# Kernel optimization log

Hardware: AMD Instinct MI355X
Metric: run time of the kernel (lower is better)

Reference implementation:

```python
import math
import jax, jax.numpy as jnp
from jax import lax


D_MODEL = 1024
BATCH = 8
SEQ = 8192
DEPTH = 2

GRID_W = 64
CTX_LEN = 256
N_BRANCH = 4
BR_WIDTH = 256
MLA_HEADS = 4
MLA_NOPE = 64
MLA_ROPE = 32
MLA_V = 64
MLA_Q_LORA = 256
MLA_KV_LORA = 128
GMLP_GROUPS = 4
GMLP_CHUNK = 128
DIFF_HEADS = 4
DIFF_D = 32
DN_HEADS = 4
DN_DK = 64
DN_DV = 64
DN_CONV = 3
DN_CHUNK = 64

Q_BLOCK = 128
ROPE_BASE = 10000.0
LN_EPS = 1e-6
DEEPNORM_ALPHA = (2 * DEPTH) ** 0.25
DEEPNORM_BETA = (8 * DEPTH) ** -0.25

MLA_COLS = MLA_Q_LORA + MLA_KV_LORA + MLA_ROPE
GMLP_COLS = 2 * BR_WIDTH
DIFF_COLS = 3 * DIFF_HEADS * 2 * DIFF_D
DN_COLS = 3 * BR_WIDTH + 4 * DN_HEADS
GATE_COLS = N_BRANCH * BR_WIDTH
IN_COLS = MLA_COLS + GMLP_COLS + DIFF_COLS + DN_COLS + GATE_COLS
IN_SPLITS = [MLA_COLS, MLA_COLS + GMLP_COLS, MLA_COLS + GMLP_COLS + DIFF_COLS,
             MLA_COLS + GMLP_COLS + DIFF_COLS + DN_COLS]


def layer_norm(x):
    xf = x.astype(jnp.float32)
    mu = jnp.mean(xf, -1, keepdims=True)
    var = jnp.mean(jnp.square(xf - mu), -1, keepdims=True)
    return ((xf - mu) * lax.rsqrt(var + LN_EPS)).astype(x.dtype)


def rms_norm(x, g):
    xf = x.astype(jnp.float32)
    return (xf * lax.rsqrt(jnp.mean(xf * xf, -1, keepdims=True) + LN_EPS)).astype(x.dtype) * g


def l2_normalize(x):
    xf = x.astype(jnp.float32)
    return (xf * lax.rsqrt(jnp.sum(xf * xf, -1, keepdims=True) + LN_EPS)).astype(x.dtype)


def axial_angles(n, rot_dim):
    rows = n // GRID_W
    row = jnp.repeat(jnp.arange(rows, dtype=jnp.float32), GRID_W)
    col = jnp.tile(jnp.arange(GRID_W, dtype=jnp.float32), rows)
    axis_dim = rot_dim // 2
    inv_freq = ROPE_BASE ** (-jnp.arange(0, axis_dim, 2, dtype=jnp.float32) / axis_dim)
    return row[:, None] * inv_freq, col[:, None] * inv_freq


def rope_1d(x, ang):
    cos = jnp.cos(ang)[None, :, None, :].astype(x.dtype)
    sin = jnp.sin(ang)[None, :, None, :].astype(x.dtype)
    x1, x2 = jnp.split(x, 2, axis=-1)
    return jnp.concatenate([x1 * cos - x2 * sin, x2 * cos + x1 * sin], -1)


def rope_2d(x, angles):
    ang_row, ang_col = angles
    xr, xc = jnp.split(x, 2, axis=-1)
    return jnp.concatenate([rope_1d(xr, ang_row), rope_1d(xc, ang_col)], -1)


def sweep_query_blocks(fn, *qs):
    b, t = qs[0].shape[:2]
    nb = t // Q_BLOCK
    blocks = tuple(jnp.swapaxes(q.reshape(b, nb, Q_BLOCK, *q.shape[2:]), 0, 1) for q in qs)
    out = lax.map(lambda blk: fn(*blk), blocks)
    return jnp.swapaxes(out, 0, 1).reshape(b, t, *out.shape[3:])


def softmax_probs(q, k, scale):
    s = jnp.einsum('bqhd,bkhd->bhqk', q, k).astype(jnp.float32) * scale
    return jax.nn.softmax(s, axis=-1)


def mla_project(p, q_norm, w_uq, kv_norm, w_ukv, angles):
    b, t = p.shape[:2]
    cq, ckv, kr = jnp.split(p, [MLA_Q_LORA, MLA_Q_LORA + MLA_KV_LORA], -1)
    q = (rms_norm(cq, q_norm) @ w_uq).reshape(b, t, MLA_HEADS, MLA_NOPE + MLA_ROPE)
    q_nope, q_rope = jnp.split(q, [MLA_NOPE], -1)
    kv = (rms_norm(ckv, kv_norm) @ w_ukv).reshape(b, t, MLA_HEADS, MLA_NOPE + MLA_V)
    k_nope, v = jnp.split(kv, [MLA_NOPE], -1)
    kr = kr[:, :, None, :]
    if angles is not None:
        q_rope = rope_2d(q_rope, angles)
        kr = rope_2d(kr, angles)
    q = jnp.concatenate([q_nope, q_rope], -1)
    k = jnp.concatenate([k_nope, jnp.broadcast_to(kr, (b, t, MLA_HEADS, MLA_ROPE))], -1)
    return q, k, v


def mla_branch(px, pc, angles, q_norm, w_uq, kv_norm, w_ukv, need_ctx):
    b, t = px.shape[:2]
    qx, kx, vx = mla_project(px, q_norm, w_uq, kv_norm, w_ukv, angles)
    qc, kc, vc = mla_project(pc, q_norm, w_uq, kv_norm, w_ukv, None)
    scale = (MLA_NOPE + MLA_ROPE) ** -0.5

    def attend(k, v):
        def block(qb):
            p = softmax_probs(qb, k, scale).astype(v.dtype)
            return jnp.einsum('bhqk,bkhd->bqhd', p, v)
        return block

    k_all = jnp.concatenate([kx, kc], 1)
    v_all = jnp.concatenate([vx, vc], 1)
    yx = sweep_query_blocks(attend(k_all, v_all), qx).reshape(b, t, BR_WIDTH)
    yc = sweep_query_blocks(attend(kc, vc), qc).reshape(b, pc.shape[1], BR_WIDTH) if need_ctx else None
    return yx, yc


def gmlp_branch(p, ln_g, w_s, b_s):
    b, t = p.shape[:2]
    z = jax.nn.gelu(p)
    u, v = jnp.split(z, 2, -1)
    v = layer_norm(v) * ln_g
    v = v.reshape(b, t // GMLP_CHUNK, GMLP_CHUNK, GMLP_GROUPS, BR_WIDTH // GMLP_GROUPS)
    v = jnp.einsum('gpq,bnqgc->bnpgc', w_s, v) + b_s.T[:, :, None]
    return u * v.reshape(b, t, BR_WIDTH)


def diff_project(p, angles):
    b, t = p.shape[:2]
    q, k, v = jnp.split(p, [2 * DIFF_HEADS * DIFF_D, 4 * DIFF_HEADS * DIFF_D], -1)
    q = q.reshape(b, t, DIFF_HEADS, 2, DIFF_D)
    k = k.reshape(b, t, DIFF_HEADS, 2, DIFF_D)
    q1, q2, k1, k2 = q[..., 0, :], q[..., 1, :], k[..., 0, :], k[..., 1, :]
    if angles is not None:
        q1, q2, k1, k2 = (rope_2d(a, angles) for a in (q1, q2, k1, k2))
    return q1, q2, k1, k2, v.reshape(b, t, DIFF_HEADS, 2 * DIFF_D)


def diff_branch(px, pc, angles, lq1, lk1, lq2, lk2, norm_g, lam_init, need_ctx):
    b, t = px.shape[:2]
    lam = (jnp.exp(jnp.sum((lq1 * lk1).astype(jnp.float32)))
           - jnp.exp(jnp.sum((lq2 * lk2).astype(jnp.float32))) + lam_init)
    scale = DIFF_D ** -0.5
    q1x, q2x, k1x, k2x, vx = diff_project(px, angles)
    q1c, q2c, k1c, k2c, vc = diff_project(pc, None)

    def attend(k1, k2, v):
        def block(q1b, q2b):
            p = softmax_probs(q1b, k1, scale) - lam * softmax_probs(q2b, k2, scale)
            return jnp.einsum('bhqk,bkhd->bqhd', p.astype(v.dtype), v)
        return block

    def finish(o):
        return (rms_norm(o, norm_g) * (1.0 - lam_init)).reshape(o.shape[0], o.shape[1], BR_WIDTH)

    k1_all = jnp.concatenate([k1x, k1c], 1)
    k2_all = jnp.concatenate([k2x, k2c], 1)
    v_all = jnp.concatenate([vx, vc], 1)
    yx = finish(sweep_query_blocks(attend(k1_all, k2_all, v_all), q1x, q2x))
    yc = finish(sweep_query_blocks(attend(k1c, k2c, vc), q1c, q2c)) if need_ctx else None
    return yx, yc


def short_conv(x, w):
    t = x.shape[1]
    pad = DN_CONV // 2
    xp = jnp.pad(x, ((0, 0), (pad, pad), (0, 0)))
    y = xp[:, 0:t] * w[0]
    for i in range(1, DN_CONV):
        y = y + xp[:, i:i + t] * w[i]
    return y


def dn_prep(p, conv_w, a_log, dt_bias):
    b, t = p.shape[:2]
    qkv, a, bb = jnp.split(p, [3 * BR_WIDTH, 3 * BR_WIDTH + 2 * DN_HEADS], -1)
    qkv = jax.nn.silu(short_conv(qkv, conv_w))
    q, k, v = jnp.split(qkv, 3, -1)
    q = l2_normalize(q.reshape(b, t, DN_HEADS, DN_DK)) * (DN_DK ** -0.5)
    k = l2_normalize(k.reshape(b, t, DN_HEADS, DN_DK))
    v = v.reshape(b, t, DN_HEADS, DN_DV)
    a = a.reshape(b, t, 2, DN_HEADS).astype(jnp.float32)
    bb = bb.reshape(b, t, 2, DN_HEADS).astype(jnp.float32)
    g = -jnp.exp(a_log.astype(jnp.float32)) * jax.nn.softplus(a + dt_bias.astype(jnp.float32))
    beta = jax.nn.sigmoid(bb)
    return q, k, v, g, beta


def gated_delta_chunked(q, k, v, g, beta, s0):
    b, t, h, _ = q.shape
    dv = v.shape[-1]
    n = t // DN_CHUNK

    def chunked(a):
        a = a.astype(jnp.float32).reshape(b, n, DN_CHUNK, h, *a.shape[3:])
        return jnp.moveaxis(a, (1, 3), (0, 2))

    qc, kc, vc, gc, bc = chunked(q), chunked(k), chunked(v), chunked(g), chunked(beta)
    gam = jnp.cumsum(gc, -1)
    idx = jnp.arange(DN_CHUNK)
    incl = idx[:, None] >= idx[None, :]
    strict = idx[:, None] > idx[None, :]
    decay = jnp.exp(jnp.where(incl, gam[..., :, None] - gam[..., None, :], -jnp.inf))
    kb = kc * bc[..., None]
    a_mat = jnp.where(strict, jnp.einsum('nbhid,nbhjd->nbhij', kb, kc) * decay, 0.0)
    m = a_mat + jnp.eye(DN_CHUNK, dtype=jnp.float32)
    u = lax.linalg.triangular_solve(m, vc * bc[..., None], left_side=True, lower=True, unit_diagonal=True)
    w = lax.linalg.triangular_solve(m, kb * jnp.exp(gam)[..., None], left_side=True, lower=True,
                                    unit_diagonal=True)
    qk = jnp.where(incl, jnp.einsum('nbhid,nbhjd->nbhij', qc, kc) * decay, 0.0)
    q_dec = qc * jnp.exp(gam)[..., None]
    k_dec = kc * jnp.exp(gam[..., -1:] - gam)[..., None]
    last = jnp.exp(gam[..., -1])

    def step(s, xs):
        u_i, w_i, qk_i, qd_i, kd_i, last_i = xs
        v_new = u_i - jnp.einsum('bhcd,bhde->bhce', w_i, s)
        o_i = jnp.einsum('bhcd,bhde->bhce', qd_i, s) + jnp.einsum('bhij,bhje->bhie', qk_i, v_new)
        s = s * last_i[..., None, None] + jnp.einsum('bhcd,bhce->bhde', kd_i, v_new)
        return s, o_i

    s, o = lax.scan(step, s0.astype(jnp.float32), (u, w, qk, q_dec, k_dec, last))
    o = jnp.moveaxis(o, (0, 2), (1, 3)).reshape(b, t, h, dv)
    return o, s


def run_direction(q, k, v, g, beta, s0, d):
    if d == 0:
        return gated_delta_chunked(q, k, v, g[:, :, 0], beta[:, :, 0], s0)
    fl = lambda a: jnp.flip(a, 1)
    o, s = gated_delta_chunked(fl(q), fl(k), fl(v), fl(g[:, :, 1]), fl(beta[:, :, 1]), s0)
    return fl(o), s


def deltanet_branch(px, pc, conv_w, a_log, dt_bias, norm_g, need_ctx):
    b, t = px.shape[:2]
    qx, kx, vx, gx, bx = dn_prep(px, conv_w, a_log, dt_bias)
    qc, kc, vc, gcx, bcx = dn_prep(pc, conv_w, a_log, dt_bias)
    s0 = jnp.zeros((b, DN_HEADS, DN_DK, DN_DV), jnp.float32)
    oc_f, sc_f = run_direction(qc, kc, vc, gcx, bcx, s0, 0)
    oc_b, sc_b = run_direction(qc, kc, vc, gcx, bcx, s0, 1)
    ox_f, _ = run_direction(qx, kx, vx, gx, bx, sc_f, 0)
    ox_b, _ = run_direction(qx, kx, vx, gx, bx, sc_b, 1)

    def finish(o):
        return rms_norm(o.astype(px.dtype), norm_g).reshape(o.shape[0], o.shape[1], BR_WIDTH)

# ... rest of the reference not shown
```

## Files before the change

### kernel.hip

```cpp
#include <hip/hip_runtime.h>
#include <hip/hip_cooperative_groups.h>
#include <cstdio>
#include <cstdint>
namespace cg = cooperative_groups;
#ifndef EXP_ATTN2
#define EXP_ATTN2 0
#endif
#ifndef EXP_SCAN2
#define EXP_SCAN2 0
#endif
#ifndef EXP_DNL2
#define EXP_DNL2 0
#endif
#ifndef EXP_SYNC
#define EXP_SYNC 0
#endif
#ifndef EXP_WIN2
#define EXP_WIN2 0
#endif
#ifndef EXP_ROWS2
#define EXP_ROWS2 0
#endif
#ifndef EXP_GATE2
#define EXP_GATE2 0
// ... 234 lines not shown
constexpr size_t WS_Y = WS_PG + 4 * UB;
constexpr size_t WS_CQN = WS_Y + 4 * UB;
constexpr size_t WS_CKVN = WS_CQN + UB;
constexpr size_t WS_Q = WS_CKVN + UB;
constexpr size_t WS_KV = WS_Q + 2 * UB;
constexpr size_t WS_KR = WS_KV + 2 * UB;
constexpr size_t WS_DQ = WS_KR + UB;
constexpr size_t WS_DK = WS_DQ + UB;
constexpr size_t WS_DV = WS_DK + UB;
constexpr size_t WS_GB = WS_DV + UB;
constexpr size_t WS_GB_BETA = WS_GB + (size_t)RH * 8 * 4;
constexpr size_t WS_GB_LAST = WS_GB_BETA + (size_t)RH * 8 * 4;
constexpr size_t WS_DW = WS_GB + UB;
constexpr size_t WS_DUT = WS_DW + 2 * UB;
constexpr size_t WS_DQK = WS_DUT + 2 * UB;
constexpr size_t WS_DQD = WS_DQK + 2 * UB;
constexpr size_t WS_DKDT = WS_DQD + 2 * UB;
constexpr size_t WS_OF = WS_DKDT + 2 * UB;
constexpr size_t WS_OB = WS_OF + UB;
constexpr size_t WS_BI = WS_OB + UB;
constexpr size_t WS_ACC = WS_BI + 4 * UB;
constexpr size_t WS_END = WS_ACC + 4 * UB;
static_assert(WS_END <= 1024 * MiB, "workspace map");
static_assert(WS_GB_LAST + 2 * NCH * 4 * 4 <= WS_DW, "GB region");

struct Params { const GAS float* in[28]; GAS float* out; GAS unsigned char* ws; };
struct HostParams { const float* in[28]; float* out; unsigned char* ws; };
enum { I_X = 0, I_C, I_CTX, I_CCTX, I_WMOD, I_BMOD, I_WIN, I_QNORM, I_WUQ, I_KVNORM, I_WUKV, I_GLNG, I_GWS, I_GBS, I_LQ1, I_LK1, I_LQ2, I_LK2, I_DNORM,
       I_CONVW, I_ALOG, I_DTB, I_DNNORM, I_WGATE, I_WBR, I_WOUT, I_LNG, I_LNB };

constexpr int LDS_BYTES = 140 * 1024;

__device__ __forceinline__ float bf2f(unsigned short h) { return __uint_as_float((unsigned)h << 16); }
__device__ __forceinline__ unsigned short f2bf(float f) { unsigned u = __float_as_uint(f); return (unsigned short)((u + 0x7fffu + ((u >> 16) & 1u)) >> 16); }
__device__ __forceinline__ unsigned pk2(float lo, float hi) { return (unsigned)f2bf(lo) | ((unsigned)f2bf(hi) << 16); }
__device__ __forceinline__ float lo2f(unsigned w) { return __uint_as_float(w << 16); }
__device__ __forceinline__ float hi2f(unsigned w) { return __uint_as_float(w & 0xffff0000u); }
__device__ __forceinline__ float shx(float v, int lane, int m) { return __int_as_float(__builtin_amdgcn_ds_bpermute((lane ^ m) << 2, __float_as_int(v))); }
template <int CTRL> __device__ __forceinline__ float dppf(float v) { return __int_as_float(__builtin_amdgcn_update_dpp(0, __float_as_int(v), CTRL, 0xf, 0xf, true)); }
__device__ __forceinline__ float gsum16(float v, int lane) { v += dppf<0xB1>(v); v += dppf<0x4E>(v); v += dppf<0x141>(v); v += dppf<0x140>(v); return v; }
__device__ __forceinline__ float wsum(float v, int lane) { v = gsum16(v, lane); v += shx(v, lane, 16); v += shx(v, lane, 32); return v; }
__device__ __forceinline__ float siluf(float x) { return x / (1.0f + __expf(-x)); }
__device__ __forceinline__ float sigmf(float x) { return 1.0f / (1.0f + __expf(-x)); }
__device__ __forceinline__ float gelu_tanh(float x) { const float u = 0.7978845608028654f * (x + 0.044715f * x * x * x); const float e = __expf(2.0f * u); const float th = 1.0f - 2.0f / (1.0f + e); return 0.5f * x * (1.0f + th); }

struct RowInfo { int b; int t; bool isctx; };
__device__ __forceinline__ RowInfo row_info(int hf, int r) {
    RowInfo ri;
    if (r < RX) { ri.b = hf * HB + (r >> 13); ri.t = r & (SEQ - 1); ri.isctx = false; }
    else { const int rc = r - RX; ri.b = hf * HB + (rc >> 8); ri.t = rc & (CL - 1); ri.isctx = true; }
    return ri;
}
__device__ __forceinline__ const GAS float* row_src(const LAS Params& P, int l, const RowInfo& ri) {
    if (!ri.isctx) return (l == 0 ? P.in[I_X] : P.out) + ((size_t)ri.b * SEQ + ri.t) * DM;
    return (l == 0 ? P.in[I_CTX] : (const GAS float*)(P.ws + WS_CTX1)) + ((size_t)ri.b * CL + ri.t) * DM;
}
__device__ __forceinline__ GAS float* row_dst(const LAS Params& P, const RowInfo& ri) {
    if (!ri.isctx) return P.out + ((size_t)ri.b * SEQ + ri.t) * DM;
    return (GAS float*)(P.ws + WS_CTX1) + ((size_t)ri.b * CL + ri.t) * DM;
}

__device__ __forceinline__ int win_src_col(int np) {
    if (np < 416) return np;
    if (np < 432) return 2464 + (np - 416);
    if (np < 512) return -1;
    if (np < 1024) return 416 + (np - 512);
    if (np < 1792) return 928 + (np - 1024);
    if (np < 2560) return 1696 + (np - 1792);
    return 2480 + (np - 2560);
}
__device__ __forceinline__ void transpose_tile(const GAS float* src, int N, int K, GAS bf16_t* dst, int n0, int k0, int kind, int nlim, LAS float* sc, int tid) {
#pragma unroll
    for (int i = 0; i < 8; ++i) {
        const int kk = (tid >> 6) + 8 * i, nn = tid & 63, np = n0 + nn;
        int scol = np; if (kind == 0) scol = win_src_col(np); else if (kind == 2 && np >= nlim) scol = -1;
        sc[nn * 65 + kk] = scol >= 0 ? src[(size_t)(k0 + kk) * N + scol] : 0.f;
    }
// ... 110 lines not shown
        const int row0 = u.pm * 256 + wr * 64 + fr, col0 = colt + wc * 32 + 8 * fq;
#pragma unroll
        for (int ai = 0; ai < 2; ++ai)
#pragma unroll
            for (int m = 0; m < 4; ++m) { GAS bf16_t* rowp = base + (size_t)(row0 + ai * 128 + m * 16) * ldc + col0;
#pragma unroll
                for (int bj = 0; bj < 2; ++bj) { const f32x4 v0 = acc[ai][bj][m][0], v1 = acc[ai][bj][m][1]; u32x4 w;
                    w.x = cvt_pk_bf16(v0[0], v0[1]); w.y = cvt_pk_bf16(v0[2], v0[3]); w.z = cvt_pk_bf16(v1[0], v1[1]); w.w = cvt_pk_bf16(v1[2], v1[3]);
                    *(GAS u32x4*)(rowp + bj * 128) = w; } }
    }
};
struct EpiPlain {
    static constexpr bool PERM = true, AFTER_DRAIN = false;
    GAS bf16_t* O; int ldc;
    __device__ __forceinline__ void operator()(const f32x4 (&acc)[2][2][4][2], const Unit& u, int wr, int wc, int fr, int fq) const {
        { const int t_ = otid(); wr = t_ >> 8; wc = (t_ >> 6) & 3; fr = t_ & 15; fq = (t_ >> 4) & 3; }
        const int row0 = u.pm * 256 + wr * 64 + fr, col0 = u.pn * 256 + wc * 32 + 8 * fq;
#pragma unroll
        for (int ai = 0; ai < 2; ++ai)
#pragma unroll
            for (int m = 0; m < 4; ++m) { GAS bf16_t* rowp = O + (size_t)(row0 + ai * 128 + m * 16) * ldc + col0;
#pragma unroll
                for (int bj = 0; bj < 2; ++bj) { const f32x4 v0 = acc[ai][bj][m][0], v1 = acc[ai][bj][m][1]; u32x4 w;
                    w.x = cvt_pk_bf16(v0[0], v0[1]); w.y = cvt_pk_bf16(v0[2], v0[3]); w.z = cvt_pk_bf16(v1[0], v1[1]); w.w = cvt_pk_bf16(v1[2], v1[3]);
                    *(GAS u32x4*)(rowp + bj * 128) = w; } }
    }
};
struct EpiGate {
    static constexpr bool PERM = true, AFTER_DRAIN = false;
    const GAS bf16_t* BI; GAS bf16_t* ACC; int first;
    __device__ __forceinline__ void operator()(const f32x4 (&acc)[2][2][4][2], const Unit& u, int wr, int wc, int fr, int fq) const {
        { const int t_ = otid(); wr = t_ >> 8; wc = (t_ >> 6) & 3; fr = t_ & 15; fq = (t_ >> 4) & 3; }
        const int row0 = u.pm * 256 + wr * 64 + fr, col0 = u.pn * 256 + wc * 32 + 8 * fq;
#pragma unroll
        for (int ai = 0; ai < 2; ++ai)
#pragma unroll
            for (int m = 0; m < 4; ++m) { const size_t off = (size_t)(row0 + ai * 128 + m * 16) * DM + col0;
#pragma unroll
                for (int bj = 0; bj < 2; ++bj) { const f32x4 v0 = acc[ai][bj][m][0], v1 = acc[ai][bj][m][1];
                    const u32x4 bw = *(const GAS u32x4*)(BI + off + bj * 128);
                    u32x4 aw = (u32x4){0u, 0u, 0u, 0u}; if (!first) aw = *(const GAS u32x4*)(ACC + off + bj * 128);
                    float o[8];
                    o[0] = lo2f(aw.x) + sigmf(v0[0]) * lo2f(bw.x); o[1] = hi2f(aw.x) + sigmf(v0[1]) * hi2f(bw.x);
                    o[2] = lo2f(aw.y) + sigmf(v0[2]) * lo2f(bw.y); o[3] = hi2f(aw.y) + sigmf(v0[3]) * hi2f(bw.y);
                    o[4] = lo2f(aw.z) + sigmf(v1[0]) * lo2f(bw.z); o[5] = hi2f(aw.z) + sigmf(v1[1]) * hi2f(bw.z);
                    o[6] = lo2f(aw.w) + sigmf(v1[2]) * lo2f(bw.w); o[7] = hi2f(aw.w) + sigmf(v1[3]) * hi2f(bw.w);
                    u32x4 w; w.x = cvt_pk_bf16(o[0], o[1]); w.y = cvt_pk_bf16(o[2], o[3]); w.z = cvt_pk_bf16(o[4], o[5]); w.w = cvt_pk_bf16(o[6], o[7]);
                    *(GAS u32x4*)(ACC + off + bj * 128) = w; } }
    }
};
struct EpiOut {
    static constexpr bool PERM = true, AFTER_DRAIN = false;
    const GAS float* xsrc; const GAS float* csrc; GAS float* xdst; GAS float* cdst; const GAS float* mod; int hf;
    __device__ __forceinline__ void operator()(const f32x4 (&acc)[2][2][4][2], const Unit& u, int wr, int wc, int fr, int fq) const {
        { const int t_ = otid(); wr = t_ >> 8; wc = (t_ >> 6) & 3; fr = t_ & 15; fq = (t_ >> 4) & 3; }
        const int row0 = u.pm * 256 + wr * 64 + fr, col0 = u.pn * 256 + wc * 32 + 8 * fq;
#pragma unroll
        for (int ai = 0; ai < 2; ++ai)
#pragma unroll
            for (int m = 0; m < 4; ++m) { const int r = row0 + ai * 128 + m * 16; const RowInfo ri = row_info(hf, r);
                const size_t ro = ri.isctx ? ((size_t)ri.b * CL + ri.t) * DM : ((size_t)ri.b * SEQ + ri.t) * DM;
                const GAS float* xs = (ri.isctx ? csrc : xsrc) + ro; GAS float* xd = (ri.isctx ? cdst : xdst) + ro;
                const GAS float* gt = mod + (size_t)(ri.isctx ? 8 : ri.b) * 3072 + 2048;
#pragma unroll
                for (int bj = 0; bj < 2; ++bj)
#pragma unroll
                    for (int n = 0; n < 2; ++n) { const int cc = col0 + bj * 128 + 4 * n;
                        const f32x4 xv = *(const GAS f32x4*)(xs + cc), g = *(const GAS f32x4*)(gt + cc);
                        const f32x4 z = xv * DN_ALPHA + g * acc[ai][bj][m][n];
                        *(GAS f32x4*)(xd + cc) = z; } }
    }
};

struct PrepRow { u32x2 cq; unsigned ckv; unsigned short kr, a, bb; u32x2 pk; u32x2 pd[3][3]; };
__device__ __forceinline__ void prep_load(const LAS Params& P, int hf, int r, int lane, PrepRow& w) {
    const GAS bf16_t* pa = (const GAS bf16_t*)(P.ws + WS_PA) + (size_t)r * 512; const RowInfo ri = row_info(hf, r);
    w.cq = *(const GAS u32x2*)(pa + 4 * lane); w.ckv = *(const GAS unsigned*)(pa + 256 + 2 * lane); w.kr = pa[384 + (lane & 31)]; w.a = pa[416 + (lane & 7)]; w.bb = pa[424 + (lane & 7)];
    w.pk = *(const GAS u32x2*)((const GAS bf16_t*)(P.ws + WS_PC) + (size_t)r * 768 + 256 + 4 * lane);
    const int seqlen = ri.isctx ? CL : SEQ; const int rp = ri.t > 0 ? r - 1 : r, rn = ri.t < seqlen - 1 ? r + 1 : r;
    const GAS bf16_t* PD = (const GAS bf16_t*)(P.ws + WS_PD);
#pragma unroll
    for (int sec = 0; sec < 3; ++sec) { const int cb = sec * 256 + 4 * lane;
        w.pd[sec][0] = *(const GAS u32x2*)(PD + (size_t)rp * 768 + cb); w.pd[sec][1] = *(const GAS u32x2*)(PD + (size_t)r * 768 + cb); w.pd[sec][2] = *(const GAS u32x2*)(PD + (size_t)rn * 768 + cb); }
}
__device__ __forceinline__ void phase_prep_rows(const LAS Params& P, int l, int hf, bool do_rope = true) {
    const int lane = otid() & 63, gw = obid() * 8 + (otid() >> 6), gs = ogrid() * 8;
    GAS bf16_t* PC = (GAS bf16_t*)(P.ws + WS_PC);
    GAS bf16_t* CQN = (GAS bf16_t*)(P.ws + WS_CQN); GAS bf16_t* CKVN = (GAS bf16_t*)(P.ws + WS_CKVN); GAS bf16_t* KR = (GAS bf16_t*)(P.ws + WS_KR);
    GAS bf16_t* DQ = (GAS bf16_t*)(P.ws + WS_DQ); GAS bf16_t* DK = (GAS bf16_t*)(P.ws + WS_DK); GAS bf16_t* DV = (GAS bf16_t*)(P.ws + WS_DV);
    GAS float* GG = (GAS float*)(P.ws + WS_GB); GAS float* BETA = (GAS float*)(P.ws + WS_GB_BETA);
    const GAS float* RC_ = (const GAS float*)(P.ws + WS_ROPE); const GAS float* RS_ = RC_ + SEQ * 16;
    if (gw >= RH) return;
    PrepRow cur, nxt; prep_load(P, hf, gw, lane, cur);
    for (int r = gw; r < RH; r += gs) {
        const RowInfo ri = row_info(hf, r);
        prep_load(P, hf, r + gs < RH ? r + gs : r, lane, nxt);
        { const u32x2 w = cur.cq; const float a0 = lo2f(w.x), a1 = hi2f(w.x), a2 = lo2f(w.y), a3 = hi2f(w.y);
          const float rs = rsqrtf(wsum(a0 * a0 + a1 * a1 + a2 * a2 + a3 * a3, lane) * (1.0f / 256.0f) + LN_EPS);
          const f32x4 g = *(const GAS f32x4*)(P.in[I_QNORM] + l * 256 + 4 * lane);
          u32x2 o; o.x = pk2(a0 * rs * g[0], a1 * rs * g[1]); o.y = pk2(a2 * rs * g[2], a3 * rs * g[3]);
          *(GAS u32x2*)(CQN + (size_t)r * 256 + 4 * lane) = o; }
        { const unsigned w = cur.ckv; const float a0 = lo2f(w), a1 = hi2f(w);
          const float rs = rsqrtf(wsum(a0 * a0 + a1 * a1, lane) * (1.0f / 128.0f) + LN_EPS);
// ... 59 lines not shown
        f32x4 acc[16];
#pragma unroll
        for (int nt = 0; nt < 16; ++nt) acc[nt] = (f32x4){0.f, 0.f, 0.f, 0.f};
#pragma unroll
        for (int gg = 0; gg < 4; ++gg) { bf16x8 af[4];
#pragma unroll
            for (int s = 0; s < 4; ++s) af[s] = *(const GAS bf16x8*)(WS_ + ((size_t)gg * 128 + 16 * wid + (lane & 15)) * 128 + 32 * s + 8 * (lane >> 4));
#pragma unroll
            for (int n4 = 0; n4 < 4; ++n4) { const int nt = gg * 4 + n4;
#pragma unroll
                for (int s = 0; s < 4; ++s) { const bf16x8 bfr = *(const LAS bf16x8*)(VT + (16 * nt + (lane & 15)) * VP + 32 * s + 8 * (lane >> 4));
                    acc[nt] = __builtin_amdgcn_mfma_f32_16x16x32_bf16(bfr, af[s], acc[nt], 0, 0, 0); } } }
#pragma unroll
        for (int nt = 0; nt < 16; ++nt) { const int gg = nt >> 2, c0 = 16 * nt + 4 * (lane >> 4), p = 16 * wid + (lane & 15); const size_t row = (size_t)(r0 + p);
            const float bs = P.in[I_GBS][((size_t)l * 4 + gg) * 128 + p];
            const u32x2 uw = *(const GAS u32x2*)(PB + row * 512 + c0), gw2 = *(const GAS u32x2*)(PG + row * 1024 + 256 + c0);
            const float o0 = gelu_tanh(lo2f(uw.x)) * (acc[nt][0] + bs) * siluf(lo2f(gw2.x)), o1 = gelu_tanh(hi2f(uw.x)) * (acc[nt][1] + bs) * siluf(hi2f(gw2.x));
            const float o2 = gelu_tanh(lo2f(uw.y)) * (acc[nt][2] + bs) * siluf(lo2f(gw2.y)), o3 = gelu_tanh(hi2f(uw.y)) * (acc[nt][3] + bs) * siluf(hi2f(gw2.y));
            u32x2 ow; ow.x = pk2(o0, o1); ow.y = pk2(o2, o3); *(GAS u32x2*)(Y1 + row * 256 + c0) = ow; }
        __syncthreads();
    }
}

__device__ __forceinline__ int dn_perm(int x) { return (x & 32) + 8 * ((x >> 2) & 3) + 4 * ((x >> 4) & 1) + (x & 3); }
__device__ __forceinline__ void phase_dn_local(const LAS Params& P, int hf, LAS unsigned char* lds) {
    const int tid = otid(), lane = tid & 63, wid = __builtin_amdgcn_readfirstlane(tid >> 6);
    constexpr int BP = 72, AP = 68;
    constexpr int OFF_T = 0, SZ_T = 3 * 64 * BP * 2, OFF_A = 2 * SZ_T, SZ_A = 64 * AP * 4, OFF_X = OFF_A + 2 * SZ_A, OFF_G = OFF_X + 64 * 128 * 4, SZ_G = 3 * 64 * 4;
    static_assert(OFF_G + 2 * SZ_G <= 140 * 1024 - 1024, "dn_local LDS map");
    LAS float* sX = (LAS float*)(lds + OFF_X);
    const GAS bf16_t* DQ = (const GAS bf16_t*)(P.ws + WS_DQ); const GAS bf16_t* DK = (const GAS bf16_t*)(P.ws + WS_DK); const GAS bf16_t* DV = (const GAS bf16_t*)(P.ws + WS_DV);
    const GAS float* GG = (const GAS float*)(P.ws + WS_GB); const GAS float* BETA = (const GAS float*)(P.ws + WS_GB_BETA); GAS float* LAST = (GAS float*)(P.ws + WS_GB_LAST);
    const int ntask = (NCH * 8 - obid() + ogrid() - 1) / ogrid();
#define DNL_S1(task_, bs_) do { const int ch = (task_) >> 3, h = ((task_) >> 1) & 3, d = (task_) & 1, rc0 = ch * 64, u = tid - 128; \
        LAS bf16_t* tb = (LAS bf16_t*)(lds + OFF_T + (bs_) * SZ_T); LAS float* sg = (LAS float*)(lds + OFF_G + (bs_) * SZ_G); \
        _Pragma("unroll") for (int k = 0; k < 4; ++k) { const int c = u + 384 * k, ten = c >> 9, rem = c & 511, i = rem >> 3, c8 = (rem & 7) * 8; \
            const size_t off = (size_t)(rc0 + (d ? 63 - i : i)) * 256 + h * 64 + c8; const GAS bf16_t* src = ten == 0 ? DQ : (ten == 1 ? DK : DV); \
            *(LAS u32x4*)(tb + ten * 64 * BP + i * BP + c8) = *(const GAS u32x4*)(src + off); } \
        if (wid == 2) { const size_t row = (size_t)(rc0 + (d ? 63 - lane : lane)); float g = GG[row * 8 + d * 4 + h]; \
            _Pragma("unroll") for (int o = 1; o < 64; o <<= 1) { const float tt = __int_as_float(__builtin_amdgcn_ds_bpermute(((lane - o) & 63) << 2, __float_as_int(g))); if (lane >= o) g += tt; } \
            sg[lane] = g; sg[64 + lane] = BETA[row * 8 + d * 4 + h]; sg[128 + lane] = __expf(g); \
            if (lane == 63) LAST[(d * NCH + ch) * 4 + h] = __expf(g); } } while (0)
#define DNL_S2(task_, bs_) do { const int ch = (task_) >> 3, h = ((task_) >> 1) & 3, d = (task_) & 1, u = tid - 128; const size_t tile = ((size_t)(d * NCH + ch) * 4 + h) * 4096; \
        GAS bf16_t* QKt = (GAS bf16_t*)(P.ws + WS_DQK) + tile; GAS bf16_t* QDt = (GAS bf16_t*)(P.ws + WS_DQD) + tile; GAS bf16_t* KDTt = (GAS bf16_t*)(P.ws + WS_DKDT) + tile; \
        const LAS bf16_t* sqb = (const LAS bf16_t*)(lds + OFF_T + (bs_) * SZ_T); const LAS bf16_t* skb = sqb + 64 * BP; \
        LAS float* sAT = (LAS float*)(lds + OFF_A + (bs_) * SZ_A); const LAS float* sgam = (const LAS float*)(lds + OFF_G + (bs_) * SZ_G); const LAS float* sbeta = sgam + 64; const LAS float* seg = sgam + 128; \
        for (int job = wid - 2; job < 26; job += 6) { \
            const bool iskk = job < 10; int mt, nt; \
            if (iskk) { const int q = job; mt = q < 1 ? 0 : (q < 3 ? 1 : (q < 6 ? 2 : 3)); nt = q - (mt * (mt + 1)) / 2; } else { const int q = job - 10; mt = q >> 2; nt = q & 3; } \
            f32x4 acc = (f32x4){0.f, 0.f, 0.f, 0.f}; \
            if (mt >= nt) { \
                const LAS bf16_t* ab = (iskk ? skb : sqb) + (16 * mt + (lane & 15)) * BP + 8 * (lane >> 4); const LAS bf16_t* bb = skb + (16 * nt + (lane & 15)) * BP + 8 * (lane >> 4); \
                _Pragma("unroll") for (int s2 = 0; s2 < 2; ++s2) { const bf16x8 fa = *(const LAS bf16x8*)(ab + 32 * s2), fb = *(const LAS bf16x8*)(bb + 32 * s2); \
                    acc = iskk ? __builtin_amdgcn_mfma_f32_16x16x32_bf16(fa, fb, acc, 0, 0, 0) : __builtin_amdgcn_mfma_f32_16x16x32_bf16(fb, fa, acc, 0, 0, 0); } } \
            if (iskk) { const int j = 16 * nt + (lane & 15); const float gj = sgam[j]; \
                _Pragma("unroll") for (int rg = 0; rg < 4; ++rg) { const int i = 16 * mt + 4 * (lane >> 4) + rg; const float dec = j < i ? __expf(sgam[i] - gj) : 0.f; \
                    sAT[j * AP + i] = sbeta[i] * acc[rg] * dec; } } \
            else { const int i = 16 * mt + (lane & 15), jb = 16 * nt + 4 * (lane >> 4); const float gi = sgam[i]; float qv[4];        \
                _Pragma("unroll") for (int rg = 0; rg < 4; ++rg) { const int j = jb + rg; qv[rg] = j <= i ? acc[rg] * __expf(gi - sgam[j]) : 0.f; } \
                u32x2 w2; w2.x = pk2(qv[0], qv[1]); w2.y = pk2(qv[2], qv[3]); *(GAS u32x2*)(QKt + i * 64 + dn_perm(jb)) = w2; } } \
        for (int it = u; it < 512; it += 384) { const int i = it >> 3, j0 = (it & 7) * 8; const int p0 = dn_perm(j0); const float egi = seg[i]; \
          const u32x4 qw = *(const LAS u32x4*)(sqb + i * BP + j0); \
          u32x2 x0, x1; x0.x = pk2(lo2f(qw.x) * egi, hi2f(qw.x) * egi); x0.y = pk2(lo2f(qw.y) * egi, hi2f(qw.y) * egi); x1.x = pk2(lo2f(qw.z) * egi, hi2f(qw.z) * egi); x1.y = pk2(lo2f(qw.w) * egi, hi2f(qw.w) * egi); \
          *(GAS u32x2*)(QDt + i * 64 + p0) = x0; *(GAS u32x2*)(QDt + i * 64 + p0 + 8) = x1; \
          const int dk = i; const float gl = sgam[63]; float kd[8]; \
          _Pragma("unroll") for (int jj = 0; jj < 8; ++jj) kd[jj] = bf2f(skb[(j0 + jj) * BP + dk]) * __expf(gl - sgam[j0 + jj]); \
          u32x2 y0, y1; y0.x = pk2(kd[0], kd[1]); y0.y = pk2(kd[2], kd[3]); y1.x = pk2(kd[4], kd[5]); y1.y = pk2(kd[6], kd[7]); \
          *(GAS u32x2*)(KDTt + dk * 64 + p0) = y0; *(GAS u32x2*)(KDTt + dk * 64 + p0 + 8) = y1; } } while (0)
    if (ntask > 0) { if (wid >= 2) DNL_S1(obid(), 0); __syncthreads(); if (wid >= 2) DNL_S2(obid(), 0); __syncthreads(); }
    for (int n = 0; n < ntask; ++n) {
        const int task = obid() + n * ogrid(), cur = n & 1, nxt = cur ^ 1; const bool has_next = n + 1 < ntask; const int tnext = task + ogrid();
        if (wid < 2) {
            const LAS bf16_t* skb = (const LAS bf16_t*)(lds + OFF_T + cur * SZ_T) + 64 * BP; const LAS bf16_t* svb = skb + 64 * BP;
            const LAS float* sAT = (const LAS float*)(lds + OFF_A + cur * SZ_A); const LAS float* sbeta = (const LAS float*)(lds + OFF_G + cur * SZ_G) + 64; const LAS float* seg = sbeta + 64;
            const int col = tid & 63; const bool isw = tid >= 64;
#pragma unroll 1
            for (int b = 0; b < 4; ++b) {
                if (b == 2) __syncthreads();
                float acc[16];
#pragma unroll
                for (int r = 0; r < 16; ++r) { const int i = 16 * b + r; acc[r] = isw ? bf2f(skb[i * BP + col]) * sbeta[i] * seg[i] : bf2f(svb[i * BP + col]) * sbeta[i]; }
#pragma unroll 8
                for (int j = 0; j < 16 * b; ++j) { const float xj = sX[j * 128 + tid];
#pragma unroll
                    for (int r4 = 0; r4 < 4; ++r4) { const f32x4 av = *(const LAS f32x4*)(sAT + j * AP + 16 * b + 4 * r4);
                        acc[4 * r4] -= av[0] * xj; acc[4 * r4 + 1] -= av[1] * xj; acc[4 * r4 + 2] -= av[2] * xj; acc[4 * r4 + 3] -= av[3] * xj; } }
                f32x4 tv[16][4];
#pragma unroll
                for (int jj = 0; jj < 16; ++jj)
#pragma unroll
                    for (int r4 = jj / 4; r4 < 4; ++r4) tv[jj][r4] = *(const LAS f32x4*)(sAT + (16 * b + jj) * AP + 16 * b + 4 * r4);
#pragma unroll
                for (int jj = 0; jj < 16; ++jj) { const float x = acc[jj]; sX[(16 * b + jj) * 128 + tid] = x;
#pragma unroll
                    for (int r4 = jj / 4; r4 < 4; ++r4) {
#pragma unroll
                        for (int e2 = 0; e2 < 4; ++e2) if (4 * r4 + e2 > jj) acc[4 * r4 + e2] -= tv[jj][r4][e2] * x; } }
            }
        } else {
            if (has_next) DNL_S1(tnext, nxt);
            __syncthreads();
            if (has_next) DNL_S2(tnext, nxt);
        }
        __syncthreads();
        { const int ch = task >> 3, h = (task >> 1) & 3, d = task & 1; const size_t tile = ((size_t)(d * NCH + ch) * 4 + h) * 4096;
          GAS bf16_t* Wt = (GAS bf16_t*)(P.ws + WS_DW) + tile; GAS bf16_t* UTt = (GAS bf16_t*)(P.ws + WS_DUT) + tile;
          const int i = tid >> 3, c8 = (tid & 7) * 8;
          u32x4 w; w.x = pk2(sX[(c8) * 128 + i], sX[(c8 + 1) * 128 + i]); w.y = pk2(sX[(c8 + 2) * 128 + i], sX[(c8 + 3) * 128 + i]);
          w.z = pk2(sX[(c8 + 4) * 128 + i], sX[(c8 + 5) * 128 + i]); w.w = pk2(sX[(c8 + 6) * 128 + i], sX[(c8 + 7) * 128 + i]);
          *(GAS u32x4*)(UTt + i * 64 + c8) = w;
          const LAS float* xr = sX + i * 128 + 64 + c8; const int p0 = dn_perm(c8);
          u32x2 y0, y1; y0.x = pk2(xr[0], xr[1]); y0.y = pk2(xr[2], xr[3]); y1.x = pk2(xr[4], xr[5]); y1.y = pk2(xr[6], xr[7]);
          *(GAS u32x2*)(Wt + i * 64 + p0) = y0; *(GAS u32x2*)(Wt + i * 64 + p0 + 8) = y1; }
        __syncthreads();
    }
#undef DNL_S1
#undef DNL_S2
}

__device__ __forceinline__ bf16x8 pack_b(const f32x4& a, const f32x4& b) {
    union { u32x4 u; bf16x8 v; } t; t.u.x = pk2(a[0], a[1]); t.u.y = pk2(a[2], a[3]); t.u.z = pk2(b[0], b[1]); t.u.w = pk2(b[2], b[3]); return t.v; }
__device__ __forceinline__ int scan_chunk(int step, int bl, int d) { return step < 4 ? (RX >> 6) + bl * 4 + (d ? 3 - step : step) : bl * 128 + (d ? 127 - (step - 4) : (step - 4)); }
__device__ __forceinline__ void dn_scan_wg(const LAS Params& P, LAS unsigned char* lds, int chain) {
    const int tid = otid(), lane = tid & 63, wid = __builtin_amdgcn_readfirstlane(tid >> 6);
    const int d = chain & 1, h = (chain >> 1) & 3, bl = chain >> 3;
    constexpr int STG = 40960;
    const GAS unsigned char* arr0 = P.ws + WS_DW;
    const GAS float* LAST = (const GAS float*)(P.ws + WS_GB_LAST);
    GAS bf16_t* O = (GAS bf16_t*)(P.ws + (d ? WS_OB : WS_OF));
#define SCAN_ISSUE(step_) do { const int ch_ = scan_chunk((step_), bl, d); const size_t tb_ = (((size_t)(d * NCH + ch_) * 4 + h) * 4096) * 2; const int so_ = ((step_) % 3) * STG; \
// ... 441 lines not shown
```

Baseline: 10.45 ms.

## Widen DeltaNet triangular solve, prefetch epilogue loads, use hardware rcp/bf16 conversion

Several unrelated changes. Sigmoid, SiLU and GELU now use the hardware reciprocal instruction, and float-to-bf16 packing uses the compiler's vector conversion. The gate and output GEMM epilogues are software-pipelined so the next row group's global loads are issued before the current group is computed. The DeltaNet triangular-solve stage moves from 2 to 4 waves, with each column split across lane pairs that exchange values via DPP, and the prefetch waves drop from 6 to 4. The rcp intrinsic slightly lowers precision, and the output epilogue now assumes every row in a tile shares the same batch and context status.

```diff
diff --git a/kernel.hip b/kernel.hip
--- a/kernel.hip
+++ b/kernel.hip
@@ -290,17 +290,18 @@
 constexpr int LDS_BYTES = 140 * 1024;
 
 __device__ __forceinline__ float bf2f(unsigned short h) { return __uint_as_float((unsigned)h << 16); }
-__device__ __forceinline__ unsigned short f2bf(float f) { unsigned u = __float_as_uint(f); return (unsigned short)((u + 0x7fffu + ((u >> 16) & 1u)) >> 16); }
-__device__ __forceinline__ unsigned pk2(float lo, float hi) { return (unsigned)f2bf(lo) | ((unsigned)f2bf(hi) << 16); }
+typedef __bf16 bf16x2_t __attribute__((ext_vector_type(2)));
+__device__ __forceinline__ unsigned pk2(float lo, float hi) { const f32x2v v = {lo, hi}; const bf16x2_t b = __builtin_convertvector(v, bf16x2_t); return __builtin_bit_cast(unsigned, b); }
+__device__ __forceinline__ unsigned short f2bf(float f) { return (unsigned short)(pk2(f, f) & 0xffffu); }
 __device__ __forceinline__ float lo2f(unsigned w) { return __uint_as_float(w << 16); }
 __device__ __forceinline__ float hi2f(unsigned w) { return __uint_as_float(w & 0xffff0000u); }
 __device__ __forceinline__ float shx(float v, int lane, int m) { return __int_as_float(__builtin_amdgcn_ds_bpermute((lane ^ m) << 2, __float_as_int(v))); }
 template <int CTRL> __device__ __forceinline__ float dppf(float v) { return __int_as_float(__builtin_amdgcn_update_dpp(0, __float_as_int(v), CTRL, 0xf, 0xf, true)); }
 __device__ __forceinline__ float gsum16(float v, int lane) { v += dppf<0xB1>(v); v += dppf<0x4E>(v); v += dppf<0x141>(v); v += dppf<0x140>(v); return v; }
 __device__ __forceinline__ float wsum(float v, int lane) { v = gsum16(v, lane); v += shx(v, lane, 16); v += shx(v, lane, 32); return v; }
-__device__ __forceinline__ float siluf(float x) { return x / (1.0f + __expf(-x)); }
-__device__ __forceinline__ float sigmf(float x) { return 1.0f / (1.0f + __expf(-x)); }
-__device__ __forceinline__ float gelu_tanh(float x) { const float u = 0.7978845608028654f * (x + 0.044715f * x * x * x); const float e = __expf(2.0f * u); const float th = 1.0f - 2.0f / (1.0f + e); return 0.5f * x * (1.0f + th); }
+__device__ __forceinline__ float siluf(float x) { return x * __builtin_amdgcn_rcpf(1.0f + __expf(-x)); }
+__device__ __forceinline__ float sigmf(float x) { return __builtin_amdgcn_rcpf(1.0f + __expf(-x)); }
+__device__ __forceinline__ float gelu_tanh(float x) { const float u = 0.7978845608028654f * (x + 0.044715f * x * x * x); const float e = __expf(2.0f * u); const float th = 1.0f - 2.0f * __builtin_amdgcn_rcpf(1.0f + e); return 0.5f * x * (1.0f + th); }
 
 struct RowInfo { int b; int t; bool isctx; };
 __device__ __forceinline__ RowInfo row_info(int hf, int r) {
@@ -477,21 +478,25 @@
     __device__ __forceinline__ void operator()(const f32x4 (&acc)[2][2][4][2], const Unit& u, int wr, int wc, int fr, int fq) const {
         { const int t_ = otid(); wr = t_ >> 8; wc = (t_ >> 6) & 3; fr = t_ & 15; fq = (t_ >> 4) & 3; }
         const int row0 = u.pm * 256 + wr * 64 + fr, col0 = u.pn * 256 + wc * 32 + 8 * fq;
-#pragma unroll
-        for (int ai = 0; ai < 2; ++ai)
-#pragma unroll
-            for (int m = 0; m < 4; ++m) { const size_t off = (size_t)(row0 + ai * 128 + m * 16) * DM + col0;
-#pragma unroll
-                for (int bj = 0; bj < 2; ++bj) { const f32x4 v0 = acc[ai][bj][m][0], v1 = acc[ai][bj][m][1];
-                    const u32x4 bw = *(const GAS u32x4*)(BI + off + bj * 128);
-                    u32x4 aw = (u32x4){0u, 0u, 0u, 0u}; if (!first) aw = *(const GAS u32x4*)(ACC + off + bj * 128);
-                    float o[8];
-                    o[0] = lo2f(aw.x) + sigmf(v0[0]) * lo2f(bw.x); o[1] = hi2f(aw.x) + sigmf(v0[1]) * hi2f(bw.x);
-                    o[2] = lo2f(aw.y) + sigmf(v0[2]) * lo2f(bw.y); o[3] = hi2f(aw.y) + sigmf(v0[3]) * hi2f(bw.y);
-                    o[4] = lo2f(aw.z) + sigmf(v1[0]) * lo2f(bw.z); o[5] = hi2f(aw.z) + sigmf(v1[1]) * hi2f(bw.z);
-                    o[6] = lo2f(aw.w) + sigmf(v1[2]) * lo2f(bw.w); o[7] = hi2f(aw.w) + sigmf(v1[3]) * hi2f(bw.w);
-                    u32x4 w; w.x = cvt_pk_bf16(o[0], o[1]); w.y = cvt_pk_bf16(o[2], o[3]); w.z = cvt_pk_bf16(o[4], o[5]); w.w = cvt_pk_bf16(o[6], o[7]);
-                    *(GAS u32x4*)(ACC + off + bj * 128) = w; } }
+        u32x4 bw[2][2], aw[2][2];
+#define EG_LOAD(g_, s_) do { const size_t off_ = (size_t)(row0 + ((g_) >> 2) * 128 + ((g_) & 3) * 16) * DM + col0; \
+            bw[s_][0] = *(const GAS u32x4*)(BI + off_); bw[s_][1] = *(const GAS u32x4*)(BI + off_ + 128); \
+            if (!first) { aw[s_][0] = *(const GAS u32x4*)(ACC + off_); aw[s_][1] = *(const GAS u32x4*)(ACC + off_ + 128); } else { aw[s_][0] = (u32x4){0u, 0u, 0u, 0u}; aw[s_][1] = (u32x4){0u, 0u, 0u, 0u}; } } while (0)
+        EG_LOAD(0, 0);
+#pragma unroll
+        for (int g = 0; g < 8; ++g) { const int ai = g >> 2, m = g & 3, s = g & 1;
+            if (g + 1 < 8) { if (s == 0) EG_LOAD(g + 1, 1); else EG_LOAD(g + 1, 0); }
+            const size_t off = (size_t)(row0 + ai * 128 + m * 16) * DM + col0;
+#pragma unroll
+            for (int bj = 0; bj < 2; ++bj) { const f32x4 v0 = acc[ai][bj][m][0], v1 = acc[ai][bj][m][1]; const u32x4 b4 = bw[s][bj], a4 = aw[s][bj];
+                float o[8];
+                o[0] = lo2f(a4.x) + sigmf(v0[0]) * lo2f(b4.x); o[1] = hi2f(a4.x) + sigmf(v0[1]) * hi2f(b4.x);
+                o[2] = lo2f(a4.y) + sigmf(v0[2]) * lo2f(b4.y); o[3] = hi2f(a4.y) + sigmf(v0[3]) * hi2f(b4.y);
+                o[4] = lo2f(a4.z) + sigmf(v1[0]) * lo2f(b4.z); o[5] = hi2f(a4.z) + sigmf(v1[1]) * hi2f(b4.z);
+                o[6] = lo2f(a4.w) + sigmf(v1[2]) * lo2f(b4.w); o[7] = hi2f(a4.w) + sigmf(v1[3]) * hi2f(b4.w);
+                u32x4 w; w.x = cvt_pk_bf16(o[0], o[1]); w.y = cvt_pk_bf16(o[2], o[3]); w.z = cvt_pk_bf16(o[4], o[5]); w.w = cvt_pk_bf16(o[6], o[7]);
+                *(GAS u32x4*)(ACC + off + bj * 128) = w; } }
+#undef EG_LOAD
     }
 };
 struct EpiOut {
@@ -500,20 +505,28 @@
     __device__ __forceinline__ void operator()(const f32x4 (&acc)[2][2][4][2], const Unit& u, int wr, int wc, int fr, int fq) const {
         { const int t_ = otid(); wr = t_ >> 8; wc = (t_ >> 6) & 3; fr = t_ & 15; fq = (t_ >> 4) & 3; }
         const int row0 = u.pm * 256 + wr * 64 + fr, col0 = u.pn * 256 + wc * 32 + 8 * fq;
-#pragma unroll
-        for (int ai = 0; ai < 2; ++ai)
-#pragma unroll
-            for (int m = 0; m < 4; ++m) { const int r = row0 + ai * 128 + m * 16; const RowInfo ri = row_info(hf, r);
-                const size_t ro = ri.isctx ? ((size_t)ri.b * CL + ri.t) * DM : ((size_t)ri.b * SEQ + ri.t) * DM;
-                const GAS float* xs = (ri.isctx ? csrc : xsrc) + ro; GAS float* xd = (ri.isctx ? cdst : xdst) + ro;
-                const GAS float* gt = mod + (size_t)(ri.isctx ? 8 : ri.b) * 3072 + 2048;
-#pragma unroll
-                for (int bj = 0; bj < 2; ++bj)
-#pragma unroll
-                    for (int n = 0; n < 2; ++n) { const int cc = col0 + bj * 128 + 4 * n;
-                        const f32x4 xv = *(const GAS f32x4*)(xs + cc), g = *(const GAS f32x4*)(gt + cc);
-                        const f32x4 z = xv * DN_ALPHA + g * acc[ai][bj][m][n];
-                        *(GAS f32x4*)(xd + cc) = z; } }
+        const RowInfo r0i = row_info(hf, u.pm * 256);
+        const GAS float* gt = mod + (size_t)(r0i.isctx ? 8 : r0i.b) * 3072 + 2048;
+        f32x4 gv[2][2];
+#pragma unroll
+        for (int bj = 0; bj < 2; ++bj)
+#pragma unroll
+            for (int n = 0; n < 2; ++n) gv[bj][n] = *(const GAS f32x4*)(gt + col0 + bj * 128 + 4 * n);
+        f32x4 xv[2][2][2];
+#define EO_ROWOFF(g_) ({ const RowInfo ri_ = row_info(hf, row0 + ((g_) >> 2) * 128 + ((g_) & 3) * 16); (size_t)(ri_.isctx ? ((size_t)ri_.b * CL + ri_.t) * DM : ((size_t)ri_.b * SEQ + ri_.t) * DM); })
+#define EO_LOAD(g_, s_) do { const size_t ro_ = EO_ROWOFF(g_); const GAS float* xs_ = (r0i.isctx ? csrc : xsrc) + ro_ + col0; \
+            xv[s_][0][0] = *(const GAS f32x4*)(xs_); xv[s_][0][1] = *(const GAS f32x4*)(xs_ + 4); xv[s_][1][0] = *(const GAS f32x4*)(xs_ + 128); xv[s_][1][1] = *(const GAS f32x4*)(xs_ + 132); } while (0)
+        EO_LOAD(0, 0);
+#pragma unroll
+        for (int g = 0; g < 8; ++g) { const int ai = g >> 2, m = g & 3, s = g & 1;
+            if (g + 1 < 8) { if (s == 0) EO_LOAD(g + 1, 1); else EO_LOAD(g + 1, 0); }
+            GAS float* xd = (r0i.isctx ? cdst : xdst) + EO_ROWOFF(g) + col0;
+#pragma unroll
+            for (int bj = 0; bj < 2; ++bj)
+#pragma unroll
+                for (int n = 0; n < 2; ++n) *(GAS f32x4*)(xd + bj * 128 + 4 * n) = xv[s][bj][n] * DN_ALPHA + gv[bj][n] * acc[ai][bj][m][n]; }
+#undef EO_LOAD
+#undef EO_ROWOFF
     }
 };
 
@@ -639,20 +652,20 @@
     const GAS bf16_t* DQ = (const GAS bf16_t*)(P.ws + WS_DQ); const GAS bf16_t* DK = (const GAS bf16_t*)(P.ws + WS_DK); const GAS bf16_t* DV = (const GAS bf16_t*)(P.ws + WS_DV);
     const GAS float* GG = (const GAS float*)(P.ws + WS_GB); const GAS float* BETA = (const GAS float*)(P.ws + WS_GB_BETA); GAS float* LAST = (GAS float*)(P.ws + WS_GB_LAST);
     const int ntask = (NCH * 8 - obid() + ogrid() - 1) / ogrid();
-#define DNL_S1(task_, bs_) do { const int ch = (task_) >> 3, h = ((task_) >> 1) & 3, d = (task_) & 1, rc0 = ch * 64, u = tid - 128; \
+#define DNL_S1(task_, bs_) do { const int ch = (task_) >> 3, h = ((task_) >> 1) & 3, d = (task_) & 1, rc0 = ch * 64, u = tid - 256; \
         LAS bf16_t* tb = (LAS bf16_t*)(lds + OFF_T + (bs_) * SZ_T); LAS float* sg = (LAS float*)(lds + OFF_G + (bs_) * SZ_G); \
-        _Pragma("unroll") for (int k = 0; k < 4; ++k) { const int c = u + 384 * k, ten = c >> 9, rem = c & 511, i = rem >> 3, c8 = (rem & 7) * 8; \
+        _Pragma("unroll") for (int k = 0; k < 6; ++k) { const int c = u + 256 * k, ten = c >> 9, rem = c & 511, i = rem >> 3, c8 = (rem & 7) * 8; \
             const size_t off = (size_t)(rc0 + (d ? 63 - i : i)) * 256 + h * 64 + c8; const GAS bf16_t* src = ten == 0 ? DQ : (ten == 1 ? DK : DV); \
             *(LAS u32x4*)(tb + ten * 64 * BP + i * BP + c8) = *(const GAS u32x4*)(src + off); } \
-        if (wid == 2) { const size_t row = (size_t)(rc0 + (d ? 63 - lane : lane)); float g = GG[row * 8 + d * 4 + h]; \
+        if (wid == 4) { const size_t row = (size_t)(rc0 + (d ? 63 - lane : lane)); float g = GG[row * 8 + d * 4 + h]; \
             _Pragma("unroll") for (int o = 1; o < 64; o <<= 1) { const float tt = __int_as_float(__builtin_amdgcn_ds_bpermute(((lane - o) & 63) << 2, __float_as_int(g))); if (lane >= o) g += tt; } \
             sg[lane] = g; sg[64 + lane] = BETA[row * 8 + d * 4 + h]; sg[128 + lane] = __expf(g); \
             if (lane == 63) LAST[(d * NCH + ch) * 4 + h] = __expf(g); } } while (0)
-#define DNL_S2(task_, bs_) do { const int ch = (task_) >> 3, h = ((task_) >> 1) & 3, d = (task_) & 1, u = tid - 128; const size_t tile = ((size_t)(d * NCH + ch) * 4 + h) * 4096; \
+#define DNL_S2(task_, bs_) do { const int ch = (task_) >> 3, h = ((task_) >> 1) & 3, d = (task_) & 1, u = tid - 256; const size_t tile = ((size_t)(d * NCH + ch) * 4 + h) * 4096; \
         GAS bf16_t* QKt = (GAS bf16_t*)(P.ws + WS_DQK) + tile; GAS bf16_t* QDt = (GAS bf16_t*)(P.ws + WS_DQD) + tile; GAS bf16_t* KDTt = (GAS bf16_t*)(P.ws + WS_DKDT) + tile; \
         const LAS bf16_t* sqb = (const LAS bf16_t*)(lds + OFF_T + (bs_) * SZ_T); const LAS bf16_t* skb = sqb + 64 * BP; \
         LAS float* sAT = (LAS float*)(lds + OFF_A + (bs_) * SZ_A); const LAS float* sgam = (const LAS float*)(lds + OFF_G + (bs_) * SZ_G); const LAS float* sbeta = sgam + 64; const LAS float* seg = sgam + 128; \
-        for (int job = wid - 2; job < 26; job += 6) { \
+        for (int job = wid - 4; job < 26; job += 4) { \
             const bool iskk = job < 10; int mt, nt; \
             if (iskk) { const int q = job; mt = q < 1 ? 0 : (q < 3 ? 1 : (q < 6 ? 2 : 3)); nt = q - (mt * (mt + 1)) / 2; } else { const int q = job - 10; mt = q >> 2; nt = q & 3; } \
             f32x4 acc = (f32x4){0.f, 0.f, 0.f, 0.f}; \
@@ -666,7 +679,7 @@
             else { const int i = 16 * mt + (lane & 15), jb = 16 * nt + 4 * (lane >> 4); const float gi = sgam[i]; float qv[4];        \
                 _Pragma("unroll") for (int rg = 0; rg < 4; ++rg) { const int j = jb + rg; qv[rg] = j <= i ? acc[rg] * __expf(gi - sgam[j]) : 0.f; } \
                 u32x2 w2; w2.x = pk2(qv[0], qv[1]); w2.y = pk2(qv[2], qv[3]); *(GAS u32x2*)(QKt + i * 64 + dn_perm(jb)) = w2; } } \
-        for (int it = u; it < 512; it += 384) { const int i = it >> 3, j0 = (it & 7) * 8; const int p0 = dn_perm(j0); const float egi = seg[i]; \
+        for (int it = u; it < 512; it += 256) { const int i = it >> 3, j0 = (it & 7) * 8; const int p0 = dn_perm(j0); const float egi = seg[i]; \
           const u32x4 qw = *(const LAS u32x4*)(sqb + i * BP + j0); \
           u32x2 x0, x1; x0.x = pk2(lo2f(qw.x) * egi, hi2f(qw.x) * egi); x0.y = pk2(lo2f(qw.y) * egi, hi2f(qw.y) * egi); x1.x = pk2(lo2f(qw.z) * egi, hi2f(qw.z) * egi); x1.y = pk2(lo2f(qw.w) * egi, hi2f(qw.w) * egi); \
           *(GAS u32x2*)(QDt + i * 64 + p0) = x0; *(GAS u32x2*)(QDt + i * 64 + p0 + 8) = x1; \
@@ -674,35 +687,33 @@
           _Pragma("unroll") for (int jj = 0; jj < 8; ++jj) kd[jj] = bf2f(skb[(j0 + jj) * BP + dk]) * __expf(gl - sgam[j0 + jj]); \
           u32x2 y0, y1; y0.x = pk2(kd[0], kd[1]); y0.y = pk2(kd[2], kd[3]); y1.x = pk2(kd[4], kd[5]); y1.y = pk2(kd[6], kd[7]); \
           *(GAS u32x2*)(KDTt + dk * 64 + p0) = y0; *(GAS u32x2*)(KDTt + dk * 64 + p0 + 8) = y1; } } while (0)
-    if (ntask > 0) { if (wid >= 2) DNL_S1(obid(), 0); __syncthreads(); if (wid >= 2) DNL_S2(obid(), 0); __syncthreads(); }
+    if (ntask > 0) { if (wid >= 4) DNL_S1(obid(), 0); __syncthreads(); if (wid >= 4) DNL_S2(obid(), 0); __syncthreads(); }
     for (int n = 0; n < ntask; ++n) {
         const int task = obid() + n * ogrid(), cur = n & 1, nxt = cur ^ 1; const bool has_next = n + 1 < ntask; const int tnext = task + ogrid();
-        if (wid < 2) {
+        if (wid < 4) {
             const LAS bf16_t* skb = (const LAS bf16_t*)(lds + OFF_T + cur * SZ_T) + 64 * BP; const LAS bf16_t* svb = skb + 64 * BP;
             const LAS float* sAT = (const LAS float*)(lds + OFF_A + cur * SZ_A); const LAS float* sbeta = (const LAS float*)(lds + OFF_G + cur * SZ_G) + 64; const LAS float* seg = sbeta + 64;
-            const int col = tid & 63; const bool isw = tid >= 64;
+            const int cg = tid >> 1, hfl = tid & 1, col = cg & 63; const bool isw = cg >= 64;
 #pragma unroll 1
             for (int b = 0; b < 4; ++b) {
                 if (b == 2) __syncthreads();
-                float acc[16];
-#pragma unroll
-                for (int r = 0; r < 16; ++r) { const int i = 16 * b + r; acc[r] = isw ? bf2f(skb[i * BP + col]) * sbeta[i] * seg[i] : bf2f(svb[i * BP + col]) * sbeta[i]; }
+                const int rb = 16 * b + 8 * hfl;
+                float acc[8];
+#pragma unroll
+                for (int r = 0; r < 8; ++r) { const int i = rb + r; acc[r] = isw ? bf2f(skb[i * BP + col]) * sbeta[i] * seg[i] : bf2f(svb[i * BP + col]) * sbeta[i]; }
 #pragma unroll 8
-                for (int j = 0; j < 16 * b; ++j) { const float xj = sX[j * 128 + tid];
-#pragma unroll
-                    for (int r4 = 0; r4 < 4; ++r4) { const f32x4 av = *(const LAS f32x4*)(sAT + j * AP + 16 * b + 4 * r4);
-                        acc[4 * r4] -= av[0] * xj; acc[4 * r4 + 1] -= av[1] * xj; acc[4 * r4 + 2] -= av[2] * xj; acc[4 * r4 + 3] -= av[3] * xj; } }
-                f32x4 tv[16][4];
-#pragma unroll
-                for (int jj = 0; jj < 16; ++jj)
-#pragma unroll
-                    for (int r4 = jj / 4; r4 < 4; ++r4) tv[jj][r4] = *(const LAS f32x4*)(sAT + (16 * b + jj) * AP + 16 * b + 4 * r4);
-#pragma unroll
-                for (int jj = 0; jj < 16; ++jj) { const float x = acc[jj]; sX[(16 * b + jj) * 128 + tid] = x;
-#pragma unroll
-                    for (int r4 = jj / 4; r4 < 4; ++r4) {
-#pragma unroll
-                        for (int e2 = 0; e2 < 4; ++e2) if (4 * r4 + e2 > jj) acc[4 * r4 + e2] -= tv[jj][r4][e2] * x; } }
+                for (int j = 0; j < 16 * b; ++j) { const float xj = sX[j * 128 + cg];
+                    const f32x4 a0 = *(const LAS f32x4*)(sAT + j * AP + rb), a1 = *(const LAS f32x4*)(sAT + j * AP + rb + 4);
+                    acc[0] -= a0[0] * xj; acc[1] -= a0[1] * xj; acc[2] -= a0[2] * xj; acc[3] -= a0[3] * xj; acc[4] -= a1[0] * xj; acc[5] -= a1[1] * xj; acc[6] -= a1[2] * xj; acc[7] -= a1[3] * xj; }
+                f32x4 tv[16][2];
+#pragma unroll
+                for (int jj = 0; jj < 16; ++jj) { tv[jj][0] = *(const LAS f32x4*)(sAT + (16 * b + jj) * AP + rb); tv[jj][1] = *(const LAS f32x4*)(sAT + (16 * b + jj) * AP + rb + 4); }
+#pragma unroll
+                for (int jj = 0; jj < 16; ++jj) { const float mine = acc[jj & 7]; const float other = dppf<0xB1>(mine);
+                    const float x = ((jj >> 3) == hfl) ? mine : other;
+                    if ((jj >> 3) == hfl) sX[(16 * b + jj) * 128 + cg] = x;
+#pragma unroll
+                    for (int r = 0; r < 8; ++r) { const float a = tv[jj][r >> 2][r & 3]; const float upd = acc[r] - a * x; acc[r] = (8 * hfl + r > jj) ? upd : acc[r]; } }
             }
         } else {
             if (has_next) DNL_S1(tnext, nxt);
```

Result: faster. 10.03 ms (-4.0%).
